# Performance work log

Measured on AMD Instinct MI355X. Metric: run time of the kernel, lower is better.

Reference implementation:

```python
import math
import jax, jax.numpy as jnp
from jax import lax

D_MODEL = 1024
BATCH = 8
SEQ = 2048
DEPTH = 1
DEC_BATCH = 128
DEC_SEQ = 4

D_MIX = 2 * D_MODEL
S5_WIDTH = D_MIX // 4
S5_GROUP = 16
S5_GROUPS = S5_WIDTH // S5_GROUP
S5_STATE = 64
SSD_WIDTH = D_MIX - S5_WIDTH
SSD_HEAD_DIM = 64
SSD_HEADS = SSD_WIDTH // SSD_HEAD_DIM
SSD_GROUPS = 4
SSD_STATE = 128
SSD_CONV = 4
SSD_CHUNK = 128
SSD_XBC = SSD_WIDTH + 2 * SSD_GROUPS * SSD_STATE
IN_WIDTH = S5_WIDTH + SSD_WIDTH + SSD_XBC + SSD_HEADS
D_FF = ((8 * D_MODEL // 3 + 255) // 256) * 256
EPS = 1e-6


def rmsnorm(x, w):
    xf = x.astype(jnp.float32)
    xf = xf * lax.rsqrt(jnp.mean(xf * xf, axis=-1, keepdims=True) + EPS)
    return (xf * w.astype(jnp.float32)).astype(x.dtype)


def swiglu(h, w_gate, w_up, w_down):
    return (jax.nn.silu(h @ w_gate) * (h @ w_up)) @ w_down


def _cplx_combine(e1, e2):
    a1r, a1i, b1r, b1i = e1
    a2r, a2i, b2r, b2i = e2
    return (a2r * a1r - a2i * a1i, a2r * a1i + a2i * a1r,
            a2r * b1r - a2i * b1i + b2r, a2r * b1i + a2i * b1r + b2i)


def s5_scan(u, s_re0, s_im0, lam_re, lam_im, log_step, b_re, b_im, c_re, c_im, d_skip):
    f32 = jnp.float32
    lam_re, lam_im = lam_re.astype(f32), lam_im.astype(f32)
    step = jnp.exp(log_step.astype(f32))[:, None]
    mag = jnp.exp(lam_re * step)
    ang = lam_im * step
    abar_re, abar_im = mag * jnp.cos(ang), mag * jnp.sin(ang)
    den = lam_re * lam_re + lam_im * lam_im
    nre, nim = abar_re - 1.0, abar_im
    coef_re = (nre * lam_re + nim * lam_im) / den
    coef_im = (nim * lam_re - nre * lam_im) / den
    b_re, b_im = b_re.astype(f32), b_im.astype(f32)
    bbar_re = coef_re[..., None] * b_re - coef_im[..., None] * b_im
    bbar_im = coef_re[..., None] * b_im + coef_im[..., None] * b_re
    bu_re = jnp.einsum('blgh,gph->lbgp', u, bbar_re)
    bu_im = jnp.einsum('blgh,gph->lbgp', u, bbar_im)
    s_re0, s_im0 = s_re0.astype(f32), s_im0.astype(f32)
    bu_re = bu_re.at[0].add(abar_re * s_re0 - abar_im * s_im0)
    bu_im = bu_im.at[0].add(abar_re * s_im0 + abar_im * s_re0)
    l = u.shape[1]
    a_re = jnp.broadcast_to(abar_re[None, None], (l, 1) + abar_re.shape)
    a_im = jnp.broadcast_to(abar_im[None, None], (l, 1) + abar_im.shape)
    _, _, x_re, x_im = lax.associative_scan(_cplx_combine, (a_re, a_im, bu_re, bu_im), axis=0)
    y = (jnp.einsum('lbgp,ghp->blgh', x_re, c_re.astype(f32))
         - jnp.einsum('lbgp,ghp->blgh', x_im, c_im.astype(f32))
         + d_skip.astype(f32) * u)
    return y, x_re[-1], x_im[-1]


def ssd_chunked(x, dt, a, bmat, cmat, h0):
    b, l, nh, p = x.shape
    g, n = bmat.shape[2], bmat.shape[3]
    r = nh // g
    cs = math.gcd(l, SSD_CHUNK)
    nc = l // cs
    xd = (x * dt[..., None]).reshape(b, nc, cs, g, r, p)
    la = (dt * a).reshape(b, nc, cs, g, r)
    bm = bmat.reshape(b, nc, cs, g, n)
    cm = cmat.reshape(b, nc, cs, g, n)
    acum = jnp.cumsum(la, axis=2)
    diff = acum[:, :, :, None] - acum[:, :, None, :]
    mask = jnp.tril(jnp.ones((cs, cs), dtype=bool))[None, None, :, :, None, None]
    decay = jnp.exp(jnp.where(mask, diff, -jnp.inf))
    cb = jnp.einsum('bclgn,bcsgn->bclsg', cm, bm)
    y_diag = jnp.einsum('bclsg,bclsgr,bcsgrp->bclgrp', cb, decay, xd)
    dstate = jnp.exp(acum[:, :, -1:] - acum)
    states = jnp.einsum('bclgn,bclgr,bclgrp->bcgrpn', bm, dstate, xd)
    chunk_decay = jnp.exp(acum[:, :, -1])

    def step(hc, inp):
        st, dec = inp
        return hc * dec[..., None, None] + st, hc

    h_init = h0.astype(jnp.float32).reshape(b, g, r, p, n)
    h_fin, h_enter = lax.scan(step, h_init, (jnp.moveaxis(states, 1, 0), jnp.moveaxis(chunk_decay, 1, 0)))
    h_enter = jnp.moveaxis(h_enter, 0, 1)
    y_off = jnp.einsum('bclgn,bcgrpn,bclgr->bclgrp', cm, h_enter, jnp.exp(acum))
    y = (y_diag + y_off).reshape(b, l, nh, p)
    return y, h_fin.reshape(b, nh, p, n)


def mixer(h, s5_re0, s5_im0, ssd0, conv0, w_in, s5_lambda_re, s5_lambda_im, s5_log_step,
          s5_b_re, s5_b_im, s5_c_re, s5_c_im, s5_d, s5_w_glu, s5_b_glu,
          ssd_conv_w, ssd_conv_b, ssd_dt_bias, ssd_a_log, ssd_d, ssd_norm, w_out):
    f32 = jnp.float32
    b, l, _ = h.shape
    proj = (h @ w_in).astype(f32)
    u, z, xbc, dt_raw = jnp.split(
        proj, [S5_WIDTH, S5_WIDTH + SSD_WIDTH, S5_WIDTH + SSD_WIDTH + SSD_XBC], axis=-1)
    y5, s5_re1, s5_im1 = s5_scan(u.reshape(b, l, S5_GROUPS, S5_GROUP), s5_re0, s5_im0,
                                 s5_lambda_re, s5_lambda_im, s5_log_step,
                                 s5_b_re, s5_b_im, s5_c_re, s5_c_im, s5_d)
    v = jax.nn.gelu(y5.reshape(b, l, S5_WIDTH))
    o5 = v * jax.nn.sigmoid(v @ s5_w_glu.astype(f32) + s5_b_glu.astype(f32))
    xbc_full = jnp.concatenate([conv0.astype(f32), xbc], axis=1)
    conv_w = ssd_conv_w.astype(f32)
    conv = ssd_conv_b.astype(f32) + sum(conv_w[k] * xbc_full[:, k:k + l] for k in range(SSD_CONV))
    conv1 = xbc_full[:, l:]
    xbc_c = jax.nn.silu(conv)
    xs, bm, cm = jnp.split(xbc_c, [SSD_WIDTH, SSD_WIDTH + SSD_GROUPS * SSD_STATE], axis=-1)
    dt = jax.nn.softplus(dt_raw + ssd_dt_bias.astype(f32))
    a = -jnp.exp(ssd_a_log.astype(f32))
    xh = xs.reshape(b, l, SSD_HEADS, SSD_HEAD_DIM)
    ys, ssd1 = ssd_chunked(xh, dt, a, bm.reshape(b, l, SSD_GROUPS, SSD_STATE),
                           cm.reshape(b, l, SSD_GROUPS, SSD_STATE), ssd0)
    ys = (ys + ssd_d.astype(f32)[:, None] * xh).reshape(b, l, SSD_WIDTH) * jax.nn.silu(z)
    yg = ys.reshape(b, l, SSD_GROUPS, SSD_WIDTH // SSD_GROUPS)
    yg = yg * lax.rsqrt(jnp.mean(yg * yg, axis=-1, keepdims=True) + EPS)
    o_ssd = yg.reshape(b, l, SSD_WIDTH) * ssd_norm.astype(f32)
    out = jnp.concatenate([o5, o_ssd], axis=-1).astype(h.dtype) @ w_out
    return out, s5_re1, s5_im1, ssd1, conv1


def setup_inputs(seed: int = 0) -> dict:
    key = jax.random.key(seed)
    ks = jax.random.split(key, 40)
    f32 = jnp.float32
    nrm = lambda k, shape, s: (jax.random.normal(k, shape, f32) * s)
    D, L = D_MODEL, DEPTH
    G, P, H = S5_GROUPS, S5_STATE, S5_GROUP
    dt0 = jnp.exp(jax.random.uniform(ks[27], (L, SSD_HEADS), f32, math.log(1e-3), math.log(1e-1)))
    return {
        "x_prompt": nrm(ks[0], (BATCH, SEQ, D), 1.0),
        "x_sample": nrm(ks[1], (DEC_BATCH, DEC_SEQ, D), 1.0),
        "state_s5_re": nrm(ks[2], (L, DEC_BATCH, G, P), 0.5),
        "state_s5_im": nrm(ks[3], (L, DEC_BATCH, G, P), 0.5),
        "state_ssd": nrm(ks[4], (L, DEC_BATCH, SSD_HEADS, SSD_HEAD_DIM, SSD_STATE), 0.1),
        "state_conv": nrm(ks[5], (L, DEC_BATCH, SSD_CONV - 1, SSD_XBC), 1.0),
        "ffn1_norm": 1.0 + nrm(ks[6], (L, D), 0.01),
        "ffn1_w_gate": nrm(ks[7], (L, D, D_FF), D ** -0.5),
        "ffn1_w_up": nrm(ks[8], (L, D, D_FF), D ** -0.5),
        "ffn1_w_down": nrm(ks[9], (L, D_FF, D), D_FF ** -0.5),
        "mix_norm": 1.0 + nrm(ks[10], (L, D), 0.01),
        "w_in": nrm(ks[11], (L, D, IN_WIDTH), D ** -0.5),
        "s5_lambda_re": -0.5 + nrm(ks[12], (L, G, P), 0.01),
        "s5_lambda_im": jnp.pi * jnp.arange(P, dtype=f32) + nrm(ks[13], (L, G, P), 0.01),
        "s5_log_step": jax.random.uniform(ks[14], (L, G), f32, math.log(1e-3), math.log(1e-1)),
        "s5_b_re": nrm(ks[15], (L, G, P, H), (2 * H) ** -0.5),
        "s5_b_im": nrm(ks[16], (L, G, P, H), (2 * H) ** -0.5),
        "s5_c_re": nrm(ks[17], (L, G, H, P), (2 * P) ** -0.5),
        "s5_c_im": nrm(ks[18], (L, G, H, P), (2 * P) ** -0.5),
        "s5_d": nrm(ks[19], (L, G, H), 1.0),
        "s5_w_glu": nrm(ks[20], (L, S5_WIDTH, S5_WIDTH), S5_WIDTH ** -0.5),
        "s5_b_glu": nrm(ks[21], (L, S5_WIDTH), 0.01),
        "ssd_conv_w": nrm(ks[22], (L, SSD_CONV, SSD_XBC), SSD_CONV ** -0.5),
        "ssd_conv_b": nrm(ks[23], (L, SSD_XBC), 0.01),
        "ssd_dt_bias": dt0 + jnp.log(-jnp.expm1(-dt0)),
        "ssd_a_log": jnp.log(jax.random.uniform(ks[24], (L, SSD_HEADS), f32, 1.0, 16.0)),
        "ssd_d": 1.0 + nrm(ks[25], (L, SSD_HEADS), 0.1),
        "ssd_norm": 1.0 + nrm(ks[26], (L, SSD_WIDTH), 0.01),
        "w_out": nrm(ks[28], (L, D_MIX, D), D_MIX ** -0.5),
        "ffn2_norm": 1.0 + nrm(ks[29], (L, D), 0.01),
        "ffn2_w_gate": nrm(ks[30], (L, D, D_FF), D ** -0.5),
        "ffn2_w_up": nrm(ks[31], (L, D, D_FF), D ** -0.5),
        "ffn2_w_down": nrm(ks[32], (L, D_FF, D), D_FF ** -0.5),
        "final_norm": 1.0 + nrm(ks[33], (D,), 0.01),
    }


def reference(x_prompt, x_sample, state_s5_re, state_s5_im, state_ssd, state_conv,
              ffn1_norm, ffn1_w_gate, ffn1_w_up, ffn1_w_down, mix_norm, w_in,
              s5_lambda_re, s5_lambda_im, s5_log_step, s5_b_re, s5_b_im, s5_c_re, s5_c_im,
              s5_d, s5_w_glu, s5_b_glu, ssd_conv_w, ssd_conv_b, ssd_dt_bias, ssd_a_log,
              ssd_d, ssd_norm, w_out, ffn2_norm, ffn2_w_gate, ffn2_w_up, ffn2_w_down, final_norm):
    f32 = jnp.float32
    xp, xs = x_prompt, x_sample
    p_states = (jnp.zeros((BATCH, S5_GROUPS, S5_STATE), f32),
                jnp.zeros((BATCH, S5_GROUPS, S5_STATE), f32),
                jnp.zeros((BATCH, SSD_HEADS, SSD_HEAD_DIM, SSD_STATE), f32),
                jnp.zeros((BATCH, SSD_CONV - 1, SSD_XBC), f32))
    new_p = ([], [], [], [])
# ... rest of the reference not shown
```

## Files before the change

kernel.hip:

```cpp
#include <hip/hip_runtime.h>
#include <hip/hip_cooperative_groups.h>
#include <cstdio>
#include <cstdint>
namespace cg = cooperative_groups;

#define LAS __attribute__((address_space(3)))
typedef unsigned short bf16_t;
typedef short bf16x8 __attribute__((ext_vector_type(8)));
typedef float f32x4 __attribute__((ext_vector_type(4)));
typedef float f32x2 __attribute__((ext_vector_type(2)));
typedef unsigned u32x4 __attribute__((ext_vector_type(4)));
typedef unsigned u32x2 __attribute__((ext_vector_type(2)));

constexpr int D = 1024, FF = 2816, NIN = 4632, NINP = 4864, DMIX = 2048;
constexpr int MP = 16384, MS = 512, M = MP + MS, SEQ = 2048, NB = 8, NSB = 128;
constexpr int XBC = 2560, SSDW = 1536, NH = 24;
constexpr float EPS = 1e-6f;
constexpr size_t O_Y = 0, O_S5RP = 17301504, O_S5IP = 17317888, O_SSDP = 17334272, O_CONVP = 18907136,
                 O_S5RS = 18968576, O_S5IS = 19230720, O_SSDS = 19492864, O_CONVS = 44658688;
constexpr size_t WS_CTL = 0, WS_BAR = 2048, WS_S5A = 16384, WS_BBAR = WS_S5A + 16384, WS_CMAT = WS_BBAR + 131072, WS_DTRAW = WS_CMAT + 131072,
                 WS_W1T = WS_DTRAW + (size_t)M * 24 * 4, WS_W1D = WS_W1T + (size_t)2 * FF * D * 2, WS_W2T = WS_W1D + (size_t)D * FF * 2,
                 WS_W2D = WS_W2T + (size_t)2 * FF * D * 2, WS_WIN = WS_W2D + (size_t)D * FF * 2, WS_WGLU = WS_WIN + (size_t)NINP * D * 2,
                 WS_WOUT = WS_WGLU + (size_t)512 * 512 * 2, WS_H = WS_WOUT + (size_t)D * DMIX * 2, WS_A = WS_H + (size_t)M * D * 2,
                 WS_XC = WS_A + (size_t)M * NINP * 2, WS_YS = WS_XC + (size_t)M * XBC * 2, WS_S5END = WS_YS + (size_t)M * SSDW * 2, WS_END = WS_S5END + (size_t)256 * 8 * 128 * 4;
// ... 129 lines not shown
            PG8_BAR; PG8_WAIT_L(0); PG8_MMA(0, 1, At, B1); PG8_BAR;
            PG8_LDA(At, 0, 1); PG8_STAGE(PG8_SA(0, 0), a2, voffA);
            PG8_BAR; PG8_WAIT_L(0); PG8_MMA(1, 0, At, B0); PG8_BAR; PG8_SCHED;
            PG8_STAGE(PG8_SB(0, 1), b2 + hstepB, voffB);
            PG8_WAIT_V(6); PG8_BAR; PG8_MMA(1, 1, At, B1); PG8_BAR;
            PG8_LDB(B0, 1, 0); PG8_SCHED; PG8_LDA(At, 1, 0); PG8_STAGE(PG8_SA(0, 1), a2 + hstepA, voffA);
            PG8_WAIT_L(8); PG8_BAR; PG8_WAIT_L(0); PG8_MMA(0, 0, At, B0); PG8_BAR; PG8_SCHED;
            PG8_LDB(B1, 1, 1); PG8_STAGE(PG8_SB(1, 0), b3, voffB);
            PG8_BAR; PG8_WAIT_L(0); PG8_MMA(0, 1, At, B1); PG8_BAR;
            PG8_LDA(At, 1, 1); PG8_STAGE(PG8_SA(1, 0), a3, voffA);
            PG8_BAR; PG8_WAIT_L(0); PG8_MMA(1, 0, At, B0); PG8_BAR; PG8_SCHED;
            PG8_STAGE(PG8_SB(1, 1), b3 + hstepB, voffB);
            PG8_WAIT_V(6); PG8_BAR; PG8_MMA(1, 1, At, B1); PG8_BAR;
                    }
        }
        if constexpr (SP2) { if (wr == 0) PG8_BAR; }
        E(acc, cur, wr, wc, fr, fq); S.done(cur);
        if (!has_next) break;
#pragma unroll
        for (int a = 0; a < 2; ++a)
#pragma unroll
            for (int b = 0; b < 2; ++b)
#pragma unroll
                for (int m = 0; m < 4; ++m)
#pragma unroll
                    for (int n = 0; n < 2; ++n) acc[a][b][m][n] = (f32x4){0.f, 0.f, 0.f, 0.f};
        cur = nxt; cA = nA; cB = nB; ++ui;
        if constexpr (SP2) { if (wr == 1) PG8_BAR; }
    }
    PG8_WAIT_V(0);
    if constexpr (!SP2) { if (wr == 0) PG8_BAR; }
    PG8_BAR;
#undef PG8_SA
#undef PG8_SB
#undef PG8_STAGE
#undef PG8_LDA
#undef PG8_LDB
#undef PG8_MMA
#undef PG8_WAIT_V
#undef PG8_WAIT_L
#undef PG8_BAR
#undef PG8_SCHED
}
}
using pg8::Unit;

struct EpiGateUp {
    bf16_t* act;
    __device__ __forceinline__ void operator()(const f32x4 (&acc)[2][2][4][2], const Unit& u, int wr, int wc, int fr, int fq) const {
#pragma unroll
        for (int ai = 0; ai < 2; ++ai)
#pragma unroll
            for (int m = 0; m < 4; ++m) {
                const int r = u.pm * 256 + ai * 128 + wr * 64 + m * 16 + fr;
                const int j = u.pn * 128 + wc * 32 + 8 * fq;
                const f32x4 g0 = acc[ai][0][m][0], g1 = acc[ai][0][m][1], u0 = acc[ai][1][m][0], u1 = acc[ai][1][m][1];
                u32x4 o; o.x = pk2(silu_f(g0[0]) * u0[0], silu_f(g0[1]) * u0[1]); o.y = pk2(silu_f(g0[2]) * u0[2], silu_f(g0[3]) * u0[3]);
                o.z = pk2(silu_f(g1[0]) * u1[0], silu_f(g1[1]) * u1[1]); o.w = pk2(silu_f(g1[2]) * u1[2], silu_f(g1[3]) * u1[3]);
                *(u32x4*)(act + (size_t)r * FF + j) = o;
            }
    }
};
struct EpiResid {
    const float* rp; const float* rs; float* y; float scale;
    __device__ __forceinline__ void operator()(const f32x4 (&acc)[2][2][4][2], const Unit& u, int wr, int wc, int fr, int fq) const {
#pragma unroll
        for (int ai = 0; ai < 2; ++ai)
#pragma unroll
            for (int m = 0; m < 4; ++m) {
                const int r = u.pm * 256 + ai * 128 + wr * 64 + m * 16 + fr;
                const float* rrow = (r < MP) ? rp + (size_t)r * D : rs + (size_t)(r - MP) * D;
                float* yrow = y + (size_t)r * D;
#pragma unroll
                for (int bj = 0; bj < 2; ++bj)
#pragma unroll
                    for (int n = 0; n < 2; ++n) {
                        const int c = u.pn * 256 + bj * 128 + wc * 32 + n * 16 + 4 * fq;
                        const f32x4 rv = *(const f32x4*)(rrow + c);
                        *(f32x4*)(yrow + c) = rv + acc[ai][bj][m][n] * scale;
                    }
            }
    }
};
struct EpiAtomic {
    float* y; float scale;
    __device__ __forceinline__ void operator()(const f32x4 (&acc)[2][2][4][2], const Unit& u, int wr, int wc, int fr, int fq) const {
#pragma unroll
        for (int ai = 0; ai < 2; ++ai)
#pragma unroll
            for (int m = 0; m < 4; ++m) {
                float* yrow = y + (size_t)(u.pm * 256 + ai * 128 + wr * 64 + m * 16 + fr) * D;
#pragma unroll
                for (int bj = 0; bj < 2; ++bj)
#pragma unroll
                    for (int n = 0; n < 2; ++n) {
                        const int c = u.pn * 256 + bj * 128 + wc * 32 + n * 16 + 4 * fq;
#pragma unroll
                        for (int e = 0; e < 4; ++e) unsafeAtomicAdd(yrow + c + e, acc[ai][bj][m][n][e] * scale);
                    }
            }
    }
};
struct EpiProj {
    bf16_t* proj; float* dtraw;
    __device__ __forceinline__ void operator()(const f32x4 (&acc)[2][2][4][2], const Unit& u, int wr, int wc, int fr, int fq) const {
#pragma unroll
        for (int ai = 0; ai < 2; ++ai)
#pragma unroll
            for (int m = 0; m < 4; ++m) {
                const int r = u.pm * 256 + ai * 128 + wr * 64 + m * 16 + fr;
#pragma unroll
                for (int bj = 0; bj < 2; ++bj) {
                    const int c = u.pn * 256 + bj * 128 + wc * 32 + 8 * fq;
                    const f32x4 v0 = acc[ai][bj][m][0], v1 = acc[ai][bj][m][1];
                    if (u.pn == 18) { if (c - 4608 < 24) { *(f32x4*)(dtraw + (size_t)r * 24 + (c - 4608)) = v0; *(f32x4*)(dtraw + (size_t)r * 24 + (c - 4608) + 4) = v1; } }
                    else { u32x4 o; o.x = pk2(v0[0], v0[1]); o.y = pk2(v0[2], v0[3]); o.z = pk2(v1[0], v1[1]); o.w = pk2(v1[2], v1[3]); *(u32x4*)(proj + (size_t)r * NINP + c) = o; }
                }
            }
    }
};
struct EpiGlu {
    const bf16_t* v; const float* bias; bf16_t* mix;
    __device__ __forceinline__ void operator()(const f32x4 (&acc)[2][2][4][2], const Unit& u, int wr, int wc, int fr, int fq) const {
#pragma unroll
        for (int ai = 0; ai < 2; ++ai)
#pragma unroll
            for (int m = 0; m < 4; ++m) {
                const int r = u.pm * 256 + ai * 128 + wr * 64 + m * 16 + fr;
#pragma unroll
                for (int bj = 0; bj < 2; ++bj)
#pragma unroll
                    for (int n = 0; n < 2; ++n) {
                        const int c = u.pn * 256 + bj * 128 + wc * 32 + n * 16 + 4 * fq;
                        const f32x4 a = acc[ai][bj][m][n]; const f32x4 bb = *(const f32x4*)(bias + c);
                        const u32x2 vv = *(const u32x2*)(v + (size_t)r * 512 + c);
                        u32x2 o; o.x = pk2(bflo(vv.x) * sigmoid_f(a[0] + bb[0]), bfhi(vv.x) * sigmoid_f(a[1] + bb[1]));
                        o.y = pk2(bflo(vv.y) * sigmoid_f(a[2] + bb[2]), bfhi(vv.y) * sigmoid_f(a[3] + bb[3]));
                        *(u32x2*)(mix + (size_t)r * DMIX + c) = o;
                    }
            }
    }
};

__device__ __forceinline__ void transpose_item(const float* W, int K, int N, bf16_t* WT, int mode, LAS float* scr, int item, int lane) {
    const int nblk = (N + 63) / 64, kb = item / nblk, nb = item % nblk, k0 = 64 * kb, n0 = 64 * nb;
    const int c4 = lane & 15, rr = lane >> 4, nn = n0 + 4 * c4;
    f32x4 v[16];
#pragma unroll
    for (int i = 0; i < 16; ++i) v[i] = (nn < N) ? *(const f32x4*)(W + (size_t)(k0 + 4 * i + rr) * N + nn) : (f32x4){0.f, 0.f, 0.f, 0.f};
#pragma unroll
    for (int i = 0; i < 16; ++i) { LAS float* d = scr + (4 * i + rr) * 65 + 4 * c4; d[0] = v[i][0]; d[1] = v[i][1]; d[2] = v[i][2]; d[3] = v[i][3]; }
    LDS_WAIT();
    const int c = lane & 7, nrow = lane >> 3;
#pragma unroll
    for (int j = 0; j < 8; ++j) { const int n = nrow + 8 * j; const LAS float* s = scr + (8 * c) * 65 + n;
        u32x4 o; o.x = pk2(s[0 * 65], s[1 * 65]); o.y = pk2(s[2 * 65], s[3 * 65]); o.z = pk2(s[4 * 65], s[5 * 65]); o.w = pk2(s[6 * 65], s[7 * 65]);
        const int jn = n0 + n;
        const int ip = 16 * ((jn >> 2) & 1) + 4 * ((jn >> 3) & 3) + (jn & 3);
        const int row = (mode == 0) ? jn : (mode == 3) ? ((jn & ~31) + ip) : ((jn >> 7) * 256 + ((jn & 127) & ~31) + ip + (mode == 5 ? 128 : 0));
        *(u32x4*)(WT + (size_t)row * K + k0 + 8 * c) = o; }
    LDS_WAIT();
}
constexpr int I_GU = (D / 64) * (FF / 64), I_DN = (FF / 64) * (D / 64), I_IN = (D / 64) * ((NIN + 63) / 64), I_GL = (512 / 64) * (512 / 64), I_OUT = (DMIX / 64) * (D / 64);
constexpr int CV_W1T = 0, CV_W1D = 2 * I_GU, CV_WIN = CV_W1D + I_DN, CV_WGLU = CV_WIN + I_IN, CV_WOUT = CV_WGLU + I_GL, CV_W2T = CV_WOUT + I_OUT, CV_W2D = CV_W2T + 2 * I_GU, CV_END = CV_W2D + I_DN;
__device__ __forceinline__ void convert_items(const Params& p, LAS unsigned char* lds, int lo, int hi, int gw, int ngw, int wave, int lane_in) {
    int lane = lane_in; asm volatile("" : "+v"(lane));
    LAS float* scr = (LAS float*)(lds + wave * 16640);
    for (int it = lo + gw; it < hi; it += ngw) {
        int r = it;
        if (r < CV_W1D) { if (r < I_GU) transpose_item(p.in[7], D, FF, (bf16_t*)(p.ws + WS_W1T), 4, scr, r, lane); else transpose_item(p.in[8], D, FF, (bf16_t*)(p.ws + WS_W1T), 5, scr, r - I_GU, lane); continue; }
        if (r < CV_WIN) { transpose_item(p.in[9], FF, D, (bf16_t*)(p.ws + WS_W1D), 0, scr, r - CV_W1D, lane); continue; }
        if (r < CV_WGLU) { transpose_item(p.in[11], D, NIN, (bf16_t*)(p.ws + WS_WIN), 3, scr, r - CV_WIN, lane); continue; }
        if (r < CV_WOUT) { transpose_item(p.in[20], 512, 512, (bf16_t*)(p.ws + WS_WGLU), 0, scr, r - CV_WGLU, lane); continue; }
        if (r < CV_W2T) { transpose_item(p.in[28], DMIX, D, (bf16_t*)(p.ws + WS_WOUT), 0, scr, r - CV_WOUT, lane); continue; }
        if (r < CV_W2D) { r -= CV_W2T; if (r < I_GU) transpose_item(p.in[30], D, FF, (bf16_t*)(p.ws + WS_W2T), 4, scr, r, lane); else transpose_item(p.in[31], D, FF, (bf16_t*)(p.ws + WS_W2T), 5, scr, r - I_GU, lane); continue; }
        transpose_item(p.in[32], FF, D, (bf16_t*)(p.ws + WS_W2D), 0, scr, r - CV_W2D, lane);
    }
}

__device__ __forceinline__ void rms_phase(const float* srcp, const float* srcs, const float* w, bf16_t* dst, int gw, int ngw, int lane_in) {
    int lane = lane_in; asm volatile("" : "+v"(lane));
    for (int m = gw * 4; m < M; m += ngw * 4) {
        const float* xrow = (m < MP) ? srcp + (size_t)m * D : srcs + (size_t)(m - MP) * D;
        f32x4 v[4][4];
#pragma unroll
        for (int r = 0; r < 4; ++r)
#pragma unroll
            for (int j = 0; j < 4; ++j) v[r][j] = ((const f32x4*)(xrow + (size_t)r * D))[lane + 64 * j];
        f32x4 ww[4];
#pragma unroll
        for (int j = 0; j < 4; ++j) ww[j] = ((const f32x4*)w)[lane + 64 * j];
#pragma unroll
        for (int r = 0; r < 4; ++r) {
            float ss = 0.f;
#pragma unroll
            for (int j = 0; j < 4; ++j) ss += (v[r][j].x * v[r][j].x + v[r][j].y * v[r][j].y) + (v[r][j].z * v[r][j].z + v[r][j].w * v[r][j].w);
            const float rstd = rsqrtf(wave_sum(ss) * (1.f / D) + EPS);
            u32x2* o8 = (u32x2*)(dst + (size_t)(m + r) * D) + lane;
#pragma unroll
            for (int j = 0; j < 4; ++j) { u32x2 o; o.x = pk2(v[r][j].x * rstd * ww[j].x, v[r][j].y * rstd * ww[j].y); o.y = pk2(v[r][j].z * rstd * ww[j].z, v[r][j].w * rstd * ww[j].w); o8[64 * j] = o; }
        }
    }
}

__device__ __forceinline__ void unpack8(const u32x4 u, float (&f)[8]) { f[0] = bflo(u.x); f[1] = bfhi(u.x); f[2] = bflo(u.y); f[3] = bfhi(u.y); f[4] = bflo(u.z); f[5] = bfhi(u.z); f[6] = bflo(u.w); f[7] = bfhi(u.w); }
#define BF_ELEM(v, e) ((((e) & 1) ? ((v)[(e) >> 1] >> 16) : ((v)[(e) >> 1] & 0xffffu)))
__device__ __forceinline__ void conv_phase(const Params& p, int gtid, int nthreads) {
    const bf16_t* proj = (const bf16_t*)(p.ws + WS_A);
    bf16_t* BCN = (bf16_t*)(p.ws + WS_XC + XC_BCN); bf16_t* XSN = (bf16_t*)(p.ws + WS_XC + XC_XSN); bf16_t* XT = (bf16_t*)(p.ws + WS_XC + XC_XT); bf16_t* BT = (bf16_t*)(p.ws + WS_H + H_BT);
    const float* cw = p.in[22]; const float* cb = p.in[23]; const float* sconv = p.in[5];
    const int NT_P = (MP / 16) * 320, NT_S = NSB * 320;
    for (int task = gtid; task < NT_P; task += nthreads) {
        const int cgp = task % 320, rb = task / 320, c0 = cgp * 8, m0 = rb * 16;
        const bool first = (m0 % SEQ) == 0, lastblk = (m0 % SEQ) == SEQ - 16;
        u32x4 raw[19];
#pragma unroll
        for (int i = 0; i < 19; ++i) raw[i] = (i >= 3 || !first) ? *(const u32x4*)(proj + (size_t)(m0 - 3 + i) * NINP + 2048 + c0) : (u32x4){0u, 0u, 0u, 0u};
        float w0[8], w1[8], w2[8], w3[8], bs[8];
#pragma unroll
        for (int e = 0; e < 8; e += 4) { *(f32x4*)&w0[e] = *(const f32x4*)(cw + c0 + e); *(f32x4*)&w1[e] = *(const f32x4*)(cw + XBC + c0 + e); *(f32x4*)&w2[e] = *(const f32x4*)(cw + 2 * XBC + c0 + e);
            *(f32x4*)&w3[e] = *(const f32x4*)(cw + 3 * XBC + c0 + e); *(f32x4*)&bs[e] = *(const f32x4*)(cb + c0 + e); }
        float r0[8], r1[8], r2[8];
        unpack8(raw[0], r0); unpack8(raw[1], r1); unpack8(raw[2], r2);
        u32x4 ov[16];
#pragma unroll
        for (int i = 0; i < 16; ++i) {
            float cur[8]; unpack8(raw[i + 3], cur);
            float o[8];
#pragma unroll
            for (int e = 0; e < 8; ++e) { const float cv = bs[e] + w0[e] * r0[e] + w1[e] * r1[e] + w2[e] * r2[e] + w3[e] * cur[e]; o[e] = silu_f(cv); r0[e] = r1[e]; r1[e] = r2[e]; r2[e] = cur[e]; }
            ov[i].x = pk2(o[0], o[1]); ov[i].y = pk2(o[2], o[3]); ov[i].z = pk2(o[4], o[5]); ov[i].w = pk2(o[6], o[7]);
            if (i >= 13 && lastblk) { float* d = p.out + O_CONVP + ((size_t)(m0 / SEQ) * 3 + (i - 13)) * XBC + c0; *(f32x4*)d = (f32x4){cur[0], cur[1], cur[2], cur[3]}; *(f32x4*)(d + 4) = (f32x4){cur[4], cur[5], cur[6], cur[7]}; }
        }
        const int bb = m0 / SEQ, t0 = m0 % SEQ, cc = t0 >> 7, l0 = t0 & 127;
        if (c0 >= 1536) {
            const int cn = c0 - 1536;
#pragma unroll
            for (int i = 0; i < 16; ++i) *(u32x4*)(BCN + (size_t)(m0 + i) * 1024 + cn) = ov[i];
        }
        if (c0 < 2048) {
            bf16_t* tb = (c0 < 1536) ? XT + ((((size_t)(bb * 16 + cc) * NH + (c0 >> 6)) * 64 + (c0 & 63)) * 128 + l0)
                                     : BT + ((((size_t)(bb * 16 + cc) * 4 + ((c0 - 1536) >> 7)) * 128 + ((c0 - 1536) & 127)) * 128 + l0);
            const bool odd = (gtid & 1) != 0;
            bf16_t* t1 = odd ? tb - 8 * 128 + 8 : tb;
            bf16_t* t2 = odd ? tb + 8 : tb + 8 * 128;
#pragma unroll
            for (int e = 0; e < 8; ++e) {
                u32x4 q0, q1;
                q0.x = BF_ELEM(ov[0], e) | (BF_ELEM(ov[1], e) << 16); q0.y = BF_ELEM(ov[2], e) | (BF_ELEM(ov[3], e) << 16); q0.z = BF_ELEM(ov[4], e) | (BF_ELEM(ov[5], e) << 16); q0.w = BF_ELEM(ov[6], e) | (BF_ELEM(ov[7], e) << 16);
                q1.x = BF_ELEM(ov[8], e) | (BF_ELEM(ov[9], e) << 16); q1.y = BF_ELEM(ov[10], e) | (BF_ELEM(ov[11], e) << 16); q1.z = BF_ELEM(ov[12], e) | (BF_ELEM(ov[13], e) << 16); q1.w = BF_ELEM(ov[14], e) | (BF_ELEM(ov[15], e) << 16);
                const u32x4 snd = odd ? q0 : q1; u32x4 rcv;
                rcv.x = __shfl_xor(snd.x, 1); rcv.y = __shfl_xor(snd.y, 1); rcv.z = __shfl_xor(snd.z, 1); rcv.w = __shfl_xor(snd.w, 1);
                *(u32x4*)(t1 + (size_t)e * 128) = odd ? rcv : q0;
                *(u32x4*)(t2 + (size_t)e * 128) = odd ? q1 : rcv;
            }
        }
    }
    for (int task = gtid; task < NT_S; task += nthreads) {
        const int cgp = task % 320, b = task / 320, c0 = cgp * 8, m0 = MP + b * 4;
        u32x4 raw[4];
#pragma unroll
        for (int i = 0; i < 4; ++i) raw[i] = *(const u32x4*)(proj + (size_t)(m0 + i) * NINP + 2048 + c0);
        float w0[8], w1[8], w2[8], w3[8], bs[8], r0[8], r1[8], r2[8];
        const float* st = sconv + (size_t)b * 3 * XBC + c0;
#pragma unroll
        for (int e = 0; e < 8; e += 4) { *(f32x4*)&w0[e] = *(const f32x4*)(cw + c0 + e); *(f32x4*)&w1[e] = *(const f32x4*)(cw + XBC + c0 + e); *(f32x4*)&w2[e] = *(const f32x4*)(cw + 2 * XBC + c0 + e);
            *(f32x4*)&w3[e] = *(const f32x4*)(cw + 3 * XBC + c0 + e); *(f32x4*)&bs[e] = *(const f32x4*)(cb + c0 + e);
            *(f32x4*)&r0[e] = *(const f32x4*)(st + e); *(f32x4*)&r1[e] = *(const f32x4*)(st + XBC + e); *(f32x4*)&r2[e] = *(const f32x4*)(st + 2 * XBC + e); }
#pragma unroll
        for (int i = 0; i < 4; ++i) {
            float cur[8]; unpack8(raw[i], cur);
// ... 346 lines not shown
    asm volatile("s_waitcnt vmcnt(0)" ::: "memory");
    __syncthreads();
    if (threadIdx.x == 0) {
        unsigned* bar = b.bar;
        __builtin_amdgcn_s_waitcnt(0);
        unsigned nloc = b.st[0], nx = b.st[1];
        if (nloc == 0u) { xcd_barrier_complete(bar, b.x, nloc, nx); b.st[0] = nloc; b.st[1] = nx; }
        const unsigned old = xb_add(&bar[XB_XSUB(b.x)], 1u);
        const unsigned gen = old / nloc;
        if (old + 1u == (gen + 1u) * nloc) {
            __builtin_amdgcn_fence(__ATOMIC_RELEASE, "agent");
            asm volatile("s_waitcnt vmcnt(0)" ::: "memory");
            const unsigned og = xb_add(&bar[XB_TOP], 1u);
            const unsigned tg = og / nx;
            if (og + 1u == (tg + 1u) * nx) xb_add(&bar[XB_TOPGEN], 1u);
            else XB_SPIN(xb_ld(&bar[XB_TOPGEN]) == tg, bar);
            __builtin_amdgcn_fence(__ATOMIC_ACQUIRE, "agent");
            xb_add(&bar[XB_XGEN(b.x)], 1u);
            asm volatile("s_waitcnt vmcnt(0)" ::: "memory");
        } else {
            XB_SPIN(xb_ld(&bar[XB_XGEN(b.x)]) == gen, bar);
            __builtin_amdgcn_fence(__ATOMIC_ACQUIRE, "agent");
            asm volatile("s_waitcnt vmcnt(0)" ::: "memory");
        }
    }
    __syncthreads();
}

__device__ __forceinline__ void seam(const XcdBarrier& b0) { XcdBarrier b = b0; asm volatile("" : "+s"(b.bar)); asm volatile("" : "+s"(b.x)); xcd_barrier(b); }

__global__ void __launch_bounds__(512, 2) hymba_fwd(Params p) {
    extern __shared__ __attribute__((aligned(16))) unsigned char smem[];
    LAS unsigned char* lds = (LAS unsigned char*)smem;
    cg::grid_group grid = cg::this_grid();
    const int tid = threadIdx.x, lane = tid & 63, wave = __builtin_amdgcn_readfirstlane(tid >> 6);
    const int G = gridDim.x, bid = blockIdx.x;
    const int gw = bid * 8 + wave, ngw = G * 8, gtid = bid * 512 + tid, nthreads = G * 512;
    unsigned* ctl = (unsigned*)(p.ws + WS_CTL);
    volatile LAS unsigned* xst = (volatile LAS unsigned*)(lds + L_XBST);
    if (tid == 0) { xst[0] = 0u; xst[1] = 0u; }
    __syncthreads();
    const XcdBarrier xb = xcd_barrier_post((unsigned*)(p.ws + WS_BAR), xst);
    bf16_t* W1T = (bf16_t*)(p.ws + WS_W1T); bf16_t* W1D = (bf16_t*)(p.ws + WS_W1D); bf16_t* W2T = (bf16_t*)(p.ws + WS_W2T); bf16_t* W2D = (bf16_t*)(p.ws + WS_W2D);
    bf16_t* WIN = (bf16_t*)(p.ws + WS_WIN); bf16_t* WGLU = (bf16_t*)(p.ws + WS_WGLU); bf16_t* WOUT = (bf16_t*)(p.ws + WS_WOUT);
    bf16_t* HB = (bf16_t*)(p.ws + WS_H); bf16_t* AB = (bf16_t*)(p.ws + WS_A); bf16_t* XC = (bf16_t*)(p.ws + WS_XC);
    float* yout = p.out + O_Y;
    pg8::StaticOrder S;

    {
        convert_items(p, lds, CV_W1T, CV_W1D, gw, ngw, wave, lane);
        rms_phase(p.in[0], p.in[1], p.in[6], HB, gw, ngw, lane);
        for (int i = gtid; i < MS * D / 4; i += nthreads) ((f32x4*)(yout + (size_t)MP * D))[i] = ((const f32x4*)p.in[1])[i];
    }
    if (p.use_cg) grid.sync();
    seam(xb);
    for (int rep = 0; rep < REP_P1; ++rep) { S.init(M, 2 * FF, G, bid); pg8::gemm_phase<true>(lds, pg8::Gemm{HB, W1T, M, 2 * FF, D, D}, S, EpiGateUp{AB});
        { const int nfull = S.nwg % G; if (nfull > 0 && bid >= nfull) convert_items(p, lds, CV_W1D, CV_WIN, (bid - nfull) * 8 + wave, (G - nfull) * 8, wave, lane); else if (nfull == 0) convert_items(p, lds, CV_W1D, CV_WIN, gw, ngw, wave, lane); }
        if (gtid >= nthreads - 2048) {
            const int idx = gtid - (nthreads - 2048), g = idx >> 6, pp = idx & 63;
            const double lr = p.in[12][idx], li = p.in[13][idx], step = exp((double)p.in[14][g]);
            const double mag = exp(lr * step), ang = li * step;
            const double are = mag * cos(ang), aim = mag * sin(ang);
            const double den = lr * lr + li * li, nre = are - 1.0, nim = aim;
            const float cre = (float)((nre * lr + nim * li) / den), cim = (float)((nim * lr - nre * li) / den);
            float* ABf = (float*)(p.ws + WS_S5A); ABf[idx] = (float)are; ABf[2048 + idx] = (float)aim;
            bf16_t* BBAR = (bf16_t*)(p.ws + WS_BBAR); bf16_t* CMAT = (bf16_t*)(p.ws + WS_CMAT);
            const float* bre = p.in[15] + (size_t)idx * 16; const float* bim = p.in[16] + (size_t)idx * 16;
#pragma unroll
            for (int hh = 0; hh < 16; hh += 2) {
                const float r0 = cre * bre[hh] - cim * bim[hh], r1 = cre * bre[hh + 1] - cim * bim[hh + 1];
                const float i0 = cre * bim[hh] + cim * bre[hh], i1 = cre * bim[hh + 1] + cim * bre[hh + 1];
                *(unsigned*)(BBAR + ((size_t)(g * 128 + pp)) * 16 + hh) = pk2(r0, r1);
                *(unsigned*)(BBAR + ((size_t)(g * 128 + 64 + pp)) * 16 + hh) = pk2(i0, i1);
            }
#pragma unroll
            for (int hh = 0; hh < 16; ++hh) {
                const float cr = p.in[17][((size_t)g * 16 + hh) * 64 + pp], ci = p.in[18][((size_t)g * 16 + hh) * 64 + pp];
                const unsigned pk = pk2(cr, -ci);
                CMAT[((size_t)(g * 16 + hh)) * 128 + pp] = (bf16_t)(pk & 0xffff); CMAT[((size_t)(g * 16 + hh)) * 128 + 64 + pp] = (bf16_t)(pk >> 16);
            }
        }
        seam(xb); }
    { S.init(MP, D, G, bid); pg8::gemm_phase<true>(lds, pg8::Gemm{AB, W1D, MP, D, FF, FF}, S, EpiResid{p.in[0], p.in[1], yout, 0.5f});
      pg8::SplitOrder S2{8 * (FF / 256), G, bid, 256}; pg8::gemm_phase<false>(lds, pg8::Gemm{AB + (size_t)MP * FF, W1D, MS, D, 256, FF}, S2, EpiAtomic{yout + (size_t)MP * D, 0.5f}); }
    { const int nsp = 8 * (FF / 256); if (G > nsp) { if (bid >= nsp) convert_items(p, lds, CV_WIN, CV_WGLU, (bid - nsp) * 8 + wave, (G - nsp) * 8, wave, lane); } else convert_items(p, lds, CV_WIN, CV_WGLU, gw, ngw, wave, lane); }
    seam(xb);
    rms_phase(yout, yout + (size_t)MP * D, p.in[10], HB, gw, ngw, lane);
    seam(xb);
    { S.init(M, NINP, G, bid); pg8::gemm_phase<true>(lds, pg8::Gemm{HB, WIN, M, NINP, D, D}, S, EpiProj{AB, (float*)(p.ws + WS_DTRAW)}); }
    { const int nfull = S.nwg % G; if (nfull > 0 && bid >= nfull) convert_items(p, lds, CV_WGLU, CV_W2T, (bid - nfull) * 8 + wave, (G - nfull) * 8, wave, lane); else if (nfull == 0) convert_items(p, lds, CV_WGLU, CV_W2T, gw, ngw, wave, lane); }
    seam(xb);
    for (int rep = 0; rep < REP_P5; ++rep) {
        for (int wi = gw; wi < 256 * 7; wi += ngw) { const int pair = wi / 7, sg = wi % 7; s5_wave_item<1>(p, lds + wave * 12800, pair & 31, pair >> 5, sg, (pair >> 5) * SEQ + sg * 256, 256, lane); }
        conv_phase(p, gtid, nthreads); seam(xb); }
    for (int rep = 0; rep < REP_P6; ++rep) {
        volatile LAS int* bc = (volatile LAS int*)(lds + L_BCAST);
        constexpr int N_SSDP = NB * NH, N_S5P = 256, N_S5S = 128, N_SSDS = NSB * NH / SMP_PAIRS;
        for (;;) {
            __syncthreads();
            if (tid == 0) *bc = (int)atomicAdd(&ctl[rep * 64], 1u);
            __syncthreads();
            int it = *bc;
            if (it >= N_SSDP + N_S5P + N_S5S + N_SSDS) break;
            if (it < N_SSDP) { ssd_prompt_item(p, lds, it / NH, it % NH); continue; }
            it -= N_SSDP;
            if (it < N_SSDS) { ssd_sample_item(p, it); continue; }
            it -= N_SSDS;
            if (it < N_S5P) { const int pair = it; s5_wave_item<2>(p, lds + wave * 12800, pair & 31, pair >> 5, wave, (pair >> 5) * SEQ + wave * 256, 256, lane); continue; }
            it -= N_S5P;
            { const int idx = it * 8 + wave; s5_wave_item<0>(p, lds + wave * 12800, idx & 31, 0, 0, MP + (idx >> 5) * 16, 16, lane); }
        }
        seam(xb);
    }
    { S.init(M, 512, G, bid); pg8::gemm_phase<true>(lds, pg8::Gemm{HB, WGLU, M, 512, 512, 512}, S, EpiGlu{HB, p.in[21], XC}); }
    { const int nglu = S.nwg; if (G > nglu) { if (bid >= nglu) convert_items(p, lds, CV_W2T, CV_END, (bid - nglu) * 8 + wave, (G - nglu) * 8, wave, lane); } else convert_items(p, lds, CV_W2T, CV_END, gw, ngw, wave, lane); }
    for (int rep = 0; rep < REP_P7; ++rep) { gatenorm_phase(p, gw, ngw, lane); seam(xb); }
    { S.init(MP, D, G, bid); pg8::gemm_phase<true>(lds, pg8::Gemm{XC, WOUT, MP, D, DMIX, DMIX}, S, EpiResid{yout, yout + (size_t)MP * D, yout, 1.0f});
      pg8::SplitOrder S2{8 * (DMIX / 256), G, bid, 256}; pg8::gemm_phase<false>(lds, pg8::Gemm{XC + (size_t)MP * DMIX, WOUT, MS, D, 256, DMIX}, S2, EpiAtomic{yout + (size_t)MP * D, 1.0f}); }
    seam(xb);
    rms_phase(yout, yout + (size_t)MP * D, p.in[29], HB, gw, ngw, lane);
    seam(xb);
    { S.init(M, 2 * FF, G, bid); pg8::gemm_phase<true>(lds, pg8::Gemm{HB, W2T, M, 2 * FF, D, D}, S, EpiGateUp{AB}); }
    seam(xb);
    { S.init(MP, D, G, bid); pg8::gemm_phase<true>(lds, pg8::Gemm{AB, W2D, MP, D, FF, FF}, S, EpiResid{yout, yout + (size_t)MP * D, yout, 0.5f});
      pg8::SplitOrder S2{8 * (FF / 256), G, bid, 256}; pg8::gemm_phase<false>(lds, pg8::Gemm{AB + (size_t)MP * FF, W2D, MS, D, 256, FF}, S2, EpiAtomic{yout + (size_t)MP * D, 0.5f}); }
    seam(xb);
    { int lane_f = lane; asm volatile("" : "+v"(lane_f));
    for (int m = gw * 4; m < M; m += ngw * 4) {
        f32x4 v[4][4], ww[4];
#pragma unroll
        for (int r = 0; r < 4; ++r)
#pragma unroll
            for (int j = 0; j < 4; ++j) v[r][j] = ((const f32x4*)(yout + (size_t)(m + r) * D))[lane_f + 64 * j];
#pragma unroll
        for (int j = 0; j < 4; ++j) ww[j] = ((const f32x4*)p.in[33])[lane_f + 64 * j];
#pragma unroll
        for (int r = 0; r < 4; ++r) {
            float ss = 0.f;
#pragma unroll
            for (int j = 0; j < 4; ++j) ss += (v[r][j].x * v[r][j].x + v[r][j].y * v[r][j].y) + (v[r][j].z * v[r][j].z + v[r][j].w * v[r][j].w);
            const float rstd = rsqrtf(wave_sum(ss) * (1.f / D) + EPS);
#pragma unroll
            for (int j = 0; j < 4; ++j) ((f32x4*)(yout + (size_t)(m + r) * D))[lane_f + 64 * j] = v[r][j] * rstd * ww[j];
        }
    } }
}

extern "C" void kernel_launch(void* const* d_in, const int* in_sizes, int n_in, void* d_out, int out_size, void* d_ws, size_t ws_size, hipStream_t stream) {
    static int grid_blocks = 0;
    if (grid_blocks == 0) {
        if (n_in != 34 || ws_size < WS_END) { fprintf(stderr, "kernel_launch: unexpected n_in %d or ws_size %zu (< %zu)\n", n_in, ws_size, (size_t)WS_END); grid_blocks = -1; return; }
        int dev = 0, cus = 0, per_cu = 0;
        hipGetDevice(&dev);
        hipDeviceGetAttribute(&cus, hipDeviceAttributeMultiprocessorCount, dev);
        hipFuncSetAttribute((const void*)hymba_fwd, hipFuncAttributeMaxDynamicSharedMemorySize, LDS_BYTES);
        hipOccupancyMaxActiveBlocksPerMultiprocessor(&per_cu, (const void*)hymba_fwd, 512, LDS_BYTES);
        if (per_cu < 1) { fprintf(stderr, "kernel_launch: occupancy query says %d blocks/CU\n", per_cu); per_cu = 1; }
        grid_blocks = cus;
    }
    if (grid_blocks < 0) return;
    if (hipMemsetAsync((char*)d_ws + WS_CTL, 0, 16384, stream) != hipSuccess) { fprintf(stderr, "kernel_launch: memset failed\n"); return; }
    Params p{};
    for (int i = 0; i < 34; ++i) p.in[i] = (const float*)d_in[i];
    p.out = (float*)d_out; p.ws = (unsigned char*)d_ws;
    void* args[] = {&p};
    hipError_t e = hipLaunchCooperativeKernel((const void*)hymba_fwd, dim3(grid_blocks), dim3(512), args, LDS_BYTES, stream);
    if (e != hipSuccess) fprintf(stderr, "cooperative launch failed: %s (grid %d)\n", hipGetErrorString(e), grid_blocks);
}
```

Measured before the change: 1.443 ms.

## Replace split-K atomic accumulation with partial buffers reduced in the following RMSNorm pass

The split-K GEMMs for the decode-sample rows used to accumulate into the residual stream with per-element float atomics. They now write each K-slice's partial tile to a workspace buffer with plain vector stores. The next row-normalisation pass (or the final norm) sums the slices into the residual and writes it back. This removes atomic contention and scalar atomic traffic, but adds extra reads of up to 11 partial slices per sample row and reuses the WS_YS workspace region, which must not be live at those points.

```diff
diff --git a/kernel.hip b/kernel.hip
--- a/kernel.hip
+++ b/kernel.hip
@@ -235,21 +235,21 @@
             }
     }
 };
-struct EpiAtomic {
-    float* y; float scale;
+struct EpiPart {
+    float* part; float scale;
     __device__ __forceinline__ void operator()(const f32x4 (&acc)[2][2][4][2], const Unit& u, int wr, int wc, int fr, int fq) const {
+        float* pb = part + (size_t)(u.kofs >> 8) * MS * D;
 #pragma unroll
         for (int ai = 0; ai < 2; ++ai)
 #pragma unroll
             for (int m = 0; m < 4; ++m) {
-                float* yrow = y + (size_t)(u.pm * 256 + ai * 128 + wr * 64 + m * 16 + fr) * D;
+                float* yrow = pb + (size_t)(u.pm * 256 + ai * 128 + wr * 64 + m * 16 + fr) * D;
 #pragma unroll
                 for (int bj = 0; bj < 2; ++bj)
 #pragma unroll
                     for (int n = 0; n < 2; ++n) {
                         const int c = u.pn * 256 + bj * 128 + wc * 32 + n * 16 + 4 * fq;
-#pragma unroll
-                        for (int e = 0; e < 4; ++e) unsafeAtomicAdd(yrow + c + e, acc[ai][bj][m][n][e] * scale);
+                        *(f32x4*)(yrow + c) = acc[ai][bj][m][n] * scale;
                     }
             }
     }
@@ -331,7 +331,7 @@
     }
 }
 
-__device__ __forceinline__ void rms_phase(const float* srcp, const float* srcs, const float* w, bf16_t* dst, int gw, int ngw, int lane_in) {
+__device__ __forceinline__ void rms_phase(const float* srcp, const float* srcs, const float* w, bf16_t* dst, int gw, int ngw, int lane_in, const float* part = nullptr, int nsl = 0, float* wb = nullptr) {
     int lane = lane_in; asm volatile("" : "+v"(lane));
     for (int m = gw * 4; m < M; m += ngw * 4) {
         const float* xrow = (m < MP) ? srcp + (size_t)m * D : srcs + (size_t)(m - MP) * D;
@@ -340,6 +340,18 @@
         for (int r = 0; r < 4; ++r)
 #pragma unroll
             for (int j = 0; j < 4; ++j) v[r][j] = ((const f32x4*)(xrow + (size_t)r * D))[lane + 64 * j];
+        if (nsl > 0 && m >= MP) {
+            for (int sl = 0; sl < nsl; ++sl) {
+#pragma unroll
+                for (int r = 0; r < 4; ++r)
+#pragma unroll
+                    for (int j = 0; j < 4; ++j) v[r][j] += ((const f32x4*)(part + ((size_t)sl * MS + (m + r - MP)) * D))[lane + 64 * j];
+            }
+#pragma unroll
+            for (int r = 0; r < 4; ++r)
+#pragma unroll
+                for (int j = 0; j < 4; ++j) ((f32x4*)(wb + (size_t)(m + r - MP) * D))[lane + 64 * j] = v[r][j];
+        }
         f32x4 ww[4];
 #pragma unroll
         for (int j = 0; j < 4; ++j) ww[j] = ((const f32x4*)w)[lane + 64 * j];
@@ -852,10 +864,10 @@
         }
         seam(xb); }
     { S.init(MP, D, G, bid); pg8::gemm_phase<true>(lds, pg8::Gemm{AB, W1D, MP, D, FF, FF}, S, EpiResid{p.in[0], p.in[1], yout, 0.5f});
-      pg8::SplitOrder S2{8 * (FF / 256), G, bid, 256}; pg8::gemm_phase<false>(lds, pg8::Gemm{AB + (size_t)MP * FF, W1D, MS, D, 256, FF}, S2, EpiAtomic{yout + (size_t)MP * D, 0.5f}); }
+      pg8::SplitOrder S2{8 * (FF / 256), G, bid, 256}; pg8::gemm_phase<false>(lds, pg8::Gemm{AB + (size_t)MP * FF, W1D, MS, D, 256, FF}, S2, EpiPart{(float*)(p.ws + WS_YS), 0.5f}); }
     { const int nsp = 8 * (FF / 256); if (G > nsp) { if (bid >= nsp) convert_items(p, lds, CV_WIN, CV_WGLU, (bid - nsp) * 8 + wave, (G - nsp) * 8, wave, lane); } else convert_items(p, lds, CV_WIN, CV_WGLU, gw, ngw, wave, lane); }
     seam(xb);
-    rms_phase(yout, yout + (size_t)MP * D, p.in[10], HB, gw, ngw, lane);
+    rms_phase(yout, yout + (size_t)MP * D, p.in[10], HB, gw, ngw, lane, (const float*)(p.ws + WS_YS), FF / 256, yout + (size_t)MP * D);
     seam(xb);
     { S.init(M, NINP, G, bid); pg8::gemm_phase<true>(lds, pg8::Gemm{HB, WIN, M, NINP, D, D}, S, EpiProj{AB, (float*)(p.ws + WS_DTRAW)}); }
     { const int nfull = S.nwg % G; if (nfull > 0 && bid >= nfull) convert_items(p, lds, CV_WGLU, CV_W2T, (bid - nfull) * 8 + wave, (G - nfull) * 8, wave, lane); else if (nfull == 0) convert_items(p, lds, CV_WGLU, CV_W2T, gw, ngw, wave, lane); }
@@ -886,14 +898,14 @@
     { const int nglu = S.nwg; if (G > nglu) { if (bid >= nglu) convert_items(p, lds, CV_W2T, CV_END, (bid - nglu) * 8 + wave, (G - nglu) * 8, wave, lane); } else convert_items(p, lds, CV_W2T, CV_END, gw, ngw, wave, lane); }
     for (int rep = 0; rep < REP_P7; ++rep) { gatenorm_phase(p, gw, ngw, lane); seam(xb); }
     { S.init(MP, D, G, bid); pg8::gemm_phase<true>(lds, pg8::Gemm{XC, WOUT, MP, D, DMIX, DMIX}, S, EpiResid{yout, yout + (size_t)MP * D, yout, 1.0f});
-      pg8::SplitOrder S2{8 * (DMIX / 256), G, bid, 256}; pg8::gemm_phase<false>(lds, pg8::Gemm{XC + (size_t)MP * DMIX, WOUT, MS, D, 256, DMIX}, S2, EpiAtomic{yout + (size_t)MP * D, 1.0f}); }
+      pg8::SplitOrder S2{8 * (DMIX / 256), G, bid, 256}; pg8::gemm_phase<false>(lds, pg8::Gemm{XC + (size_t)MP * DMIX, WOUT, MS, D, 256, DMIX}, S2, EpiPart{(float*)(p.ws + WS_YS), 1.0f}); }
     seam(xb);
-    rms_phase(yout, yout + (size_t)MP * D, p.in[29], HB, gw, ngw, lane);
+    rms_phase(yout, yout + (size_t)MP * D, p.in[29], HB, gw, ngw, lane, (const float*)(p.ws + WS_YS), DMIX / 256, yout + (size_t)MP * D);
     seam(xb);
     { S.init(M, 2 * FF, G, bid); pg8::gemm_phase<true>(lds, pg8::Gemm{HB, W2T, M, 2 * FF, D, D}, S, EpiGateUp{AB}); }
     seam(xb);
     { S.init(MP, D, G, bid); pg8::gemm_phase<true>(lds, pg8::Gemm{AB, W2D, MP, D, FF, FF}, S, EpiResid{yout, yout + (size_t)MP * D, yout, 0.5f});
-      pg8::SplitOrder S2{8 * (FF / 256), G, bid, 256}; pg8::gemm_phase<false>(lds, pg8::Gemm{AB + (size_t)MP * FF, W2D, MS, D, 256, FF}, S2, EpiAtomic{yout + (size_t)MP * D, 0.5f}); }
+      pg8::SplitOrder S2{8 * (FF / 256), G, bid, 256}; pg8::gemm_phase<false>(lds, pg8::Gemm{AB + (size_t)MP * FF, W2D, MS, D, 256, FF}, S2, EpiPart{(float*)(p.ws + WS_YS), 0.5f}); }
     seam(xb);
     { int lane_f = lane; asm volatile("" : "+v"(lane_f));
     for (int m = gw * 4; m < M; m += ngw * 4) {
@@ -902,6 +914,15 @@
         for (int r = 0; r < 4; ++r)
 #pragma unroll
             for (int j = 0; j < 4; ++j) v[r][j] = ((const f32x4*)(yout + (size_t)(m + r) * D))[lane_f + 64 * j];
+        if (m >= MP) {
+            const float* part = (const float*)(p.ws + WS_YS);
+            for (int sl = 0; sl < FF / 256; ++sl) {
+#pragma unroll
+                for (int r = 0; r < 4; ++r)
+#pragma unroll
+                    for (int j = 0; j < 4; ++j) v[r][j] += ((const f32x4*)(part + ((size_t)sl * MS + (m + r - MP)) * D))[lane_f + 64 * j];
+            }
+        }
 #pragma unroll
         for (int j = 0; j < 4; ++j) ww[j] = ((const f32x4*)p.in[33])[lane_f + 64 * j];
 #pragma unroll
```

New measurement: 1.325 ms. 8.2% less time.
